# Performance work log

Hardware: AMD Instinct MI355X
Metric: run time of the kernel (lower is better)

## Reference

```python
import math
import jax, jax.numpy as jnp
from jax import lax

D_MODEL = 1024
BATCH = 8
SEQ = 2048
DEPTH = 2

D_S5 = 256
S5_GROUP = 16
S5_GROUPS = D_S5 // S5_GROUP
S5_STATE = 64
D_RG = 256
RG_BLOCKS = 8
RG_BLOCK = D_RG // RG_BLOCKS
RG_CONV = 4
RG_C = 8.0
N_HEADS = 8
N_KV_HEADS = 2
HEAD_DIM = 64
D_ATTN = N_HEADS * HEAD_DIM
KV_DIM = N_KV_HEADS * HEAD_DIM
Q_PER_KV = N_HEADS // N_KV_HEADS
IDX_HEADS = 8
IDX_DIM = 64
TOPK_MAX = 256
Q_BLOCK = 128
D_MIX = D_S5 + D_RG + D_ATTN
ROPE_THETA = 10000.0
D_FF = -(-8 * D_MODEL // (3 * 256)) * 256
D_PLE = 256
ALPHA = (2.0 * DEPTH) ** 0.25
BETA = (8.0 * DEPTH) ** -0.25
LN_EPS = 1e-5
IN_SIZES = (D_S5, D_RG, D_RG, D_ATTN, KV_DIM, KV_DIM, IDX_HEADS * IDX_DIM, IDX_DIM, IDX_HEADS)
N_IN = sum(IN_SIZES)


def _split_points():
    pts, acc = [], 0
    for s in IN_SIZES[:-1]:
        acc += s
        pts.append(acc)
    return pts


def layer_norm(x, g, b):
    xf = x.astype(jnp.float32)
    mu = jnp.mean(xf, axis=-1, keepdims=True)
    var = jnp.mean(jnp.square(xf - mu), axis=-1, keepdims=True)
    return ((xf - mu) * lax.rsqrt(var + LN_EPS) * g + b).astype(x.dtype)


def rope_tables(positions, dim):
    inv = ROPE_THETA ** (-jnp.arange(0, dim, 2, dtype=jnp.float32) / dim)
    ang = positions.astype(jnp.float32)[..., None] * inv
    return jnp.cos(ang)[:, :, None, :], jnp.sin(ang)[:, :, None, :]


def rope(x, cos, sin):
    cos = cos.astype(x.dtype)
    sin = sin.astype(x.dtype)
    x1, x2 = jnp.split(x, 2, axis=-1)
    return jnp.concatenate([x1 * cos - x2 * sin, x2 * cos + x1 * sin], axis=-1)


def _complex_linear_combine(e1, e2):
    a1r, a1i, b1r, b1i = e1
    a2r, a2i, b2r, b2i = e2
    ar = a2r * a1r - a2i * a1i
    ai = a2r * a1i + a2i * a1r
    br = a2r * b1r - a2i * b1i + b2r
    bi = a2r * b1i + a2i * b1r + b2i
    return ar, ai, br, bi


def _real_linear_combine(e1, e2):
    a1, b1 = e1
    a2, b2 = e2
    return a2 * a1, a2 * b1 + b2


def s5_mixer(u, lam_re, lam_im, log_step, b_re, b_im, c_re, c_im, d_skip, w_glu, b_glu):
    bsz, L, _ = u.shape
    uf = u.astype(jnp.float32)
    ug = uf.reshape(bsz, L, S5_GROUPS, S5_GROUP)
    lr = lam_re.astype(jnp.float32)
    li = lam_im.astype(jnp.float32)
    step = jnp.exp(log_step.astype(jnp.float32))[:, None]
    mag = jnp.exp(lr * step)
    ar = mag * jnp.cos(li * step)
    ai = mag * jnp.sin(li * step)
    den = lr * lr + li * li
    nr, ni = ar - 1.0, ai
    cr = (nr * lr + ni * li) / den
    ci = (ni * lr - nr * li) / den
    br = b_re.astype(jnp.float32)
    bi = b_im.astype(jnp.float32)
    bbr = cr[..., None] * br - ci[..., None] * bi
    bbi = cr[..., None] * bi + ci[..., None] * br
    bu_r = jnp.einsum('blgc,gpc->blgp', ug, bbr)
    bu_i = jnp.einsum('blgc,gpc->blgp', ug, bbi)
    a_r = jnp.broadcast_to(ar, bu_r.shape)
    a_i = jnp.broadcast_to(ai, bu_r.shape)
    _, _, xr, xi = lax.associative_scan(_complex_linear_combine, (a_r, a_i, bu_r, bu_i), axis=1)
    y = (jnp.einsum('blgp,gcp->blgc', xr, c_re.astype(jnp.float32))
         - jnp.einsum('blgp,gcp->blgc', xi, c_im.astype(jnp.float32)))
    y = y.reshape(bsz, L, D_S5) + d_skip.astype(jnp.float32) * uf
    y = jax.nn.gelu(y)
    y = y * jax.nn.sigmoid(y @ w_glu.astype(jnp.float32) + b_glu.astype(jnp.float32))
    return y.astype(u.dtype)


def rglru_mixer(xr, gate, conv_w, conv_b, wa, ba, wx, bx, lam):
    bsz, L, _ = xr.shape
    xpad = jnp.pad(xr, ((0, 0), (RG_CONV - 1, 0), (0, 0)))
    xc = conv_b
    for k in range(RG_CONV):
        xc = xc + conv_w[k] * xpad[:, k:k + L]
    xb = xc.reshape(bsz, L, RG_BLOCKS, RG_BLOCK)
    r = jax.nn.sigmoid(jnp.einsum('blhi,hij->blhj', xb, wa).reshape(bsz, L, D_RG) + ba)
    ig = jax.nn.sigmoid(jnp.einsum('blhi,hij->blhj', xb, wx).reshape(bsz, L, D_RG) + bx)
    log_a = -RG_C * r.astype(jnp.float32) * jax.nn.softplus(-lam.astype(jnp.float32))
    a = jnp.exp(log_a)
    mult = jnp.sqrt(-jnp.expm1(2.0 * log_a))
    bvals = mult * (ig * xc).astype(jnp.float32)
    _, h = lax.associative_scan(_real_linear_combine, (a, bvals), axis=1)
    return h.astype(xr.dtype) * jax.nn.gelu(gate)


def dsa_mixer(q, k, v, qi, ki, wi, positions):
    bsz, L, _ = q.shape
    q = q.reshape(bsz, L, N_HEADS, HEAD_DIM)
    k = k.reshape(bsz, L, N_KV_HEADS, HEAD_DIM)
    v = v.reshape(bsz, L, N_KV_HEADS, HEAD_DIM)
    qi = qi.reshape(bsz, L, IDX_HEADS, IDX_DIM)
    cos, sin = rope_tables(positions, HEAD_DIM)
    q = rope(q, cos, sin)
    k = rope(k, cos, sin)
    qi = rope(qi, cos, sin)
    ki = rope(ki[:, :, None, :], cos, sin)[:, :, 0]
    top = min(TOPK_MAX, L // 4)
    nblk = L // Q_BLOCK
    q_b = q.reshape(bsz, nblk, Q_BLOCK, N_KV_HEADS, Q_PER_KV, HEAD_DIM).transpose(1, 0, 2, 3, 4, 5)
    qi_b = qi.reshape(bsz, nblk, Q_BLOCK, IDX_HEADS, IDX_DIM).transpose(1, 0, 2, 3, 4)
    wi_b = wi.reshape(bsz, nblk, Q_BLOCK, IDX_HEADS).transpose(1, 0, 2, 3)
    key_pos = jnp.arange(L)
    idx_scale = (IDX_HEADS * IDX_DIM) ** -0.5
    att_scale = HEAD_DIM ** -0.5

    def block(args):
        blk, qb, qib, wib = args
        t = blk * Q_BLOCK + jnp.arange(Q_BLOCK)
        causal = key_pos[None, :] <= t[:, None]
        rel = jax.nn.relu(jnp.einsum('bthd,bsd->bths', qib, ki).astype(jnp.float32))
        score = jnp.einsum('bths,bth->bts', rel, wib.astype(jnp.float32)) * idx_scale
        score = jnp.where(causal[None], score, -jnp.inf)
        _, idx = lax.top_k(score, top)
        valid = idx <= t[None, :, None]
        k_sel = jax.vmap(lambda kk, ii: kk[ii])(k, idx)
        v_sel = jax.vmap(lambda vv, ii: vv[ii])(v, idx)
        logits = jnp.einsum('btgrd,btkgd->btgrk', qb, k_sel).astype(jnp.float32) * att_scale
        logits = jnp.where(valid[:, :, None, None, :], logits, -jnp.inf)
        probs = jax.nn.softmax(logits, axis=-1).astype(v.dtype)
        o = jnp.einsum('btgrk,btkgd->btgrd', probs, v_sel)
        return o.reshape(bsz, Q_BLOCK, D_ATTN)

    out = lax.map(block, (jnp.arange(nblk), q_b, qi_b, wi_b))
    return out.transpose(1, 0, 2, 3).reshape(bsz, L, D_ATTN)


def setup_inputs(seed: int = 0) -> dict:
    key = jax.random.key(seed)
    ks = iter(jax.random.split(key, 48))
    f32 = jnp.float32

    def nrm(shape, scale):
        return scale * jax.random.normal(next(ks), shape, f32)

    x = nrm((BATCH, SEQ, D_MODEL), 1.0)
    p = nrm((DEPTH, BATCH, SEQ, D_PLE), 1.0)
    offs = jax.random.randint(next(ks), (BATCH, 1), 0, 4096, dtype=jnp.int32)
    positions = (offs + jnp.arange(SEQ, dtype=jnp.int32)[None, :]).astype(jnp.int32)
    ln_emb_g = 1.0 + nrm((D_MODEL,), 0.02)
    ln_emb_b = nrm((D_MODEL,), 0.02)
    w_in = nrm((DEPTH, D_MODEL, N_IN), D_MODEL ** -0.5)
    s5_lam_re = -0.5 + nrm((DEPTH, S5_GROUPS, S5_STATE), 0.01)
    s5_lam_im = math.pi * jnp.arange(S5_STATE, dtype=f32) + nrm((DEPTH, S5_GROUPS, S5_STATE), 0.01)
    s5_log_step = jax.random.uniform(next(ks), (DEPTH, S5_GROUPS), f32, math.log(1e-3), math.log(1e-1))
    s5_b_re = nrm((DEPTH, S5_GROUPS, S5_STATE, S5_GROUP), (2 * S5_GROUP) ** -0.5)
    s5_b_im = nrm((DEPTH, S5_GROUPS, S5_STATE, S5_GROUP), (2 * S5_GROUP) ** -0.5)
    s5_c_re = nrm((DEPTH, S5_GROUPS, S5_GROUP, S5_STATE), S5_STATE ** -0.5)
    s5_c_im = nrm((DEPTH, S5_GROUPS, S5_GROUP, S5_STATE), S5_STATE ** -0.5)
    s5_d = nrm((DEPTH, D_S5), 1.0)
    s5_w_glu = nrm((DEPTH, D_S5, D_S5), D_S5 ** -0.5)
    s5_b_glu = nrm((DEPTH, D_S5), 0.02)
    rg_conv_w = nrm((DEPTH, RG_CONV, D_RG), RG_CONV ** -0.5)
    rg_conv_b = nrm((DEPTH, D_RG), 0.02)
    rg_wa = nrm((DEPTH, RG_BLOCKS, RG_BLOCK, RG_BLOCK), RG_BLOCK ** -0.5)
    rg_ba = nrm((DEPTH, D_RG), 0.02)
    rg_wx = nrm((DEPTH, RG_BLOCKS, RG_BLOCK, RG_BLOCK), RG_BLOCK ** -0.5)
    rg_bx = nrm((DEPTH, D_RG), 0.02)
    a_c = jax.random.uniform(next(ks), (DEPTH, D_RG), f32, 0.9, 0.999)
    a0 = a_c ** (1.0 / RG_C)
    rg_lam = jnp.log(a0) - jnp.log1p(-a0)
    w_out = nrm((DEPTH, D_MIX, D_MODEL), BETA * D_MIX ** -0.5)
    ln1_g = 1.0 + nrm((DEPTH, D_MODEL), 0.02)
    ln1_b = nrm((DEPTH, D_MODEL), 0.02)
    ffn_w_up = nrm((DEPTH, D_MODEL, 2 * D_FF), D_MODEL ** -0.5)
    ffn_w_down = nrm((DEPTH, D_FF, D_MODEL), BETA * D_FF ** -0.5)
    ple_w_gate = nrm((DEPTH, D_MODEL, D_MODEL), D_MODEL ** -0.5)
    ple_w_proj = nrm((DEPTH, D_PLE, D_MODEL), BETA * D_PLE ** -0.5)
    ln2_g = 1.0 + nrm((DEPTH, D_MODEL), 0.02)
    ln2_b = nrm((DEPTH, D_MODEL), 0.02)
    return {
        "x": x, "p": p, "positions": positions,
        "ln_emb_g": ln_emb_g, "ln_emb_b": ln_emb_b, "w_in": w_in,
        "s5_lam_re": s5_lam_re, "s5_lam_im": s5_lam_im, "s5_log_step": s5_log_step,
        "s5_b_re": s5_b_re, "s5_b_im": s5_b_im, "s5_c_re": s5_c_re, "s5_c_im": s5_c_im,
        "s5_d": s5_d, "s5_w_glu": s5_w_glu, "s5_b_glu": s5_b_glu,
        "rg_conv_w": rg_conv_w, "rg_conv_b": rg_conv_b, "rg_wa": rg_wa, "rg_ba": rg_ba,
        "rg_wx": rg_wx, "rg_bx": rg_bx, "rg_lam": rg_lam,
        "w_out": w_out, "ln1_g": ln1_g, "ln1_b": ln1_b,
        "ffn_w_up": ffn_w_up, "ffn_w_down": ffn_w_down,
        "ple_w_gate": ple_w_gate, "ple_w_proj": ple_w_proj,
        "ln2_g": ln2_g, "ln2_b": ln2_b,
    }


def reference(x, p, positions, ln_emb_g, ln_emb_b, w_in,
              s5_lam_re, s5_lam_im, s5_log_step, s5_b_re, s5_b_im, s5_c_re, s5_c_im,
              s5_d, s5_w_glu, s5_b_glu,
              rg_conv_w, rg_conv_b, rg_wa, rg_ba, rg_wx, rg_bx, rg_lam,
              w_out, ln1_g, ln1_b, ffn_w_up, ffn_w_down, ple_w_gate, ple_w_proj,
              ln2_g, ln2_b):
    pts = _split_points()
    h = layer_norm(x, ln_emb_g, ln_emb_b)
    for i in range(DEPTH):
        proj = h @ w_in[i]
        u_s5, x_rg, g_rg, q, k, v, qi, ki, wi = jnp.split(proj, pts, axis=-1)
        y_s5 = s5_mixer(u_s5, s5_lam_re[i], s5_lam_im[i], s5_log_step[i], s5_b_re[i], s5_b_im[i],
                        s5_c_re[i], s5_c_im[i], s5_d[i], s5_w_glu[i], s5_b_glu[i])
        y_rg = rglru_mixer(x_rg, g_rg, rg_conv_w[i], rg_conv_b[i], rg_wa[i], rg_ba[i],
                           rg_wx[i], rg_bx[i], rg_lam[i])
        y_at = dsa_mixer(q, k, v, qi, ki, wi, positions)
        mix = jnp.concatenate([y_s5, y_rg, y_at], axis=-1) @ w_out[i]
        h = layer_norm(ALPHA * h + mix, ln1_g[i], ln1_b[i])
# ... rest of the reference not shown
```

## Files before the change

### kernel.hip

```cpp
#include <hip/hip_runtime.h>
#include <hip/hip_cooperative_groups.h>
#include <cstdio>
#include <cstdint>
namespace cg = cooperative_groups;
namespace pg8 {
#define PG8_LAS __attribute__((address_space(3)))
typedef unsigned short bf16_t;
typedef short bf16x8 __attribute__((ext_vector_type(8)));
typedef float f32x4 __attribute__((ext_vector_type(4)));
typedef unsigned u32x4 __attribute__((ext_vector_type(4)));
constexpr int BM = 256, BK = 64, HALF = 128, HTB = HALF * BK * 2  , STAGE_BYTES = 8 * HTB, NXCD = 8, WGM = 8;

__host__ __device__ __forceinline__ int lds_byte(int r, int c) { const int st = (r >> 4) * 2 + (c >> 5), rr = r & 15, cc = c & 31, ob = rr * 64 + cc * 2; return st * 1024 + (ob ^ (((ob >> 9) & 1) << 5)); }
__host__ __device__ __forceinline__ void stage_rc(int b, int& R, int& C) { const int st = b / 1024, sb = b % 1024, swz = sb ^ (((sb >> 9) & 1) << 5); R = (st >> 1) * 16 + swz / 64; C = (st & 1) * 32 + (swz % 64) / 2; }
__host__ __device__ __forceinline__ int perm32(int rho) { const int n = rho >> 4, i = rho & 15; return 8 * (i >> 2) + 4 * n + (i & 3); }

struct Unit { int pm, pn; };
struct Gemm { const bf16_t* A; const bf16_t* Bt; int M, N, K; };

struct StaticOrder {
    int nM, nN, nwg, G, c;
    __host__ __device__ void init(int M, int N, int G_, int c_) { nM = M / BM; nN = N / BM; nwg = nM * nN; G = G_; c = c_; }
    __host__ __device__ bool next(int i, Unit& u) const {
        const long L = (long)i * G + c; if (L >= nwg) return false;
// ... 393 lines not shown
    const int gw = c.bid * NWAVES + c.wave, NGW = c.G * NWAVES;
    const int gt = c.bid * NTHREADS + c.tid, NGT = c.G * NTHREADS;
    {
        LAS float* scr = (LAS float*)(c.lds + c.wave * 16384);
        constexpr int I_IN = 16 * (N_INP / 32), I_OUT = 16 * 32, I_UP = 16 * (NUP / 32), I_DOWN = (DFF / 64) * 32, I_GATE = 16 * 32, I_PP = 4 * 32, I_GLU = 4 * 8;
        constexpr int I_LAYER = I_IN + I_OUT + I_UP + I_DOWN + I_GATE + I_PP + I_GLU;
        for (int it = gw; it < DEPTH * I_LAYER; it += NGW) {
            const int L = it / I_LAYER; int r = it % I_LAYER; unsigned char* wl = c.ws + WS_W + (size_t)L * W_LAYER;
            if (r < I_IN) { transpose_item(INF_(5, float) + (size_t)L * D * N_IN, D, N_IN, (bf16_t*)(wl + OW_IN), 1, scr, r, N_INP / 32, c.lane); continue; } r -= I_IN;
            if (r < I_OUT) { transpose_item(INF_(23, float) + (size_t)L * D * D, D, D, (bf16_t*)(wl + OW_OUT), 0, scr, r, 32, c.lane); continue; } r -= I_OUT;
            if (r < I_UP) { transpose_item(INF_(26, float) + (size_t)L * D * NUP, D, NUP, (bf16_t*)(wl + OW_UP), 2, scr, r, NUP / 32, c.lane); continue; } r -= I_UP;
            if (r < I_DOWN) { transpose_item(INF_(27, float) + (size_t)L * DFF * D, DFF, D, (bf16_t*)(wl + OW_DOWN), 0, scr, r, 32, c.lane); continue; } r -= I_DOWN;
            if (r < I_GATE) { transpose_item(INF_(28, float) + (size_t)L * D * D, D, D, (bf16_t*)(wl + OW_GATE), 0, scr, r, 32, c.lane); continue; } r -= I_GATE;
            if (r < I_PP) { transpose_item(INF_(29, float) + (size_t)L * 256 * D, 256, D, (bf16_t*)(wl + OW_PPROJ), 0, scr, r, 32, c.lane); continue; } r -= I_PP;
            transpose_item(INF_(14, float) + (size_t)L * 256 * 256, 256, 256, (bf16_t*)(wl + OW_GLU), 0, scr, r, 8, c.lane);
        }
    }
    {
        float* ROPE = (float*)(c.ws + WS_ROPE); const int* pos = INF_(2, int);
        for (int e = gt; e < M * 32; e += NGT) { const int m = e >> 5, i = e & 31;
            const float inv = (float)pow(10000.0, -(double)i / 32.0); const float ang = (float)pos[m] * inv;
            ROPE[(size_t)m * 64 + i] = (float)cos((double)ang); ROPE[(size_t)m * 64 + 32 + i] = (float)sin((double)ang); }
    }
    {
        const float* x = INF_(0, float); float* H = c.a->out; bf16_t* HN = (bf16_t*)(c.ws + WS_HN);
        for (int m = gw; m < M; m += NGW) ln_row(x + (size_t)m * D, INF_(3, float), INF_(4, float), H + (size_t)m * D, HN + (size_t)m * D, c.lane);
    }
    for (int e = gt; e < DEPTH * 1024; e += NGT) {
        const int L = e >> 10, gp = e & 1023, g = gp >> 6, p = gp & 63; unsigned char* tb = c.ws + WS_TAB + (size_t)L * TAB_LAYER;
        const double lr = INF_(6, float)[L * 1024 + gp], li = INF_(7, float)[L * 1024 + gp], st = exp((double)INF_(8, float)[L * 16 + g]);
        const double mag = exp(lr * st), ar = mag * cos(li * st), ai = mag * sin(li * st);
        const double mag64 = exp(64.0 * lr * st), ar64 = mag64 * cos(64.0 * li * st), ai64 = mag64 * sin(64.0 * li * st);
        ((f32x4*)(tb + TAB_LAM))[gp] = (f32x4){(float)ar, (float)ai, (float)ar64, (float)ai64};
        const double den = lr * lr + li * li, nr = ar - 1.0, ni = ai, cr = (nr * lr + ni * li) / den, ci = (ni * lr - nr * li) / den;
        const float* bre = INF_(9, float) + ((size_t)L * 1024 + gp) * 16; const float* bim = INF_(10, float) + ((size_t)L * 1024 + gp) * 16;
        float* BBR = (float*)(tb + TAB_BBR); float* BBI = (float*)(tb + TAB_BBI);
        for (int q = 0; q < 16; ++q) { const double br = bre[q], bi = bim[q]; BBR[(g * 16 + q) * 64 + p] = (float)(cr * br - ci * bi); BBI[(g * 16 + q) * 64 + p] = (float)(cr * bi + ci * br); }
        const float* cre = INF_(11, float) + (size_t)L * 16384 + g * 1024; const float* cim = INF_(12, float) + (size_t)L * 16384 + g * 1024;
        unsigned* CM = (unsigned*)(tb + TAB_CM);
        for (int co = 0; co < 16; ++co) CM[(g * 16 + co) * 64 + p] = pkbf(cre[co * 64 + p], -cim[co * 64 + p]);
    }
    for (int e = gt; e < DEPTH * 256; e += NGT) { const int L = e >> 8, j = e & 255; const float lam = INF_(22, float)[e];
        ((float*)(c.ws + WS_TAB + (size_t)L * TAB_LAYER + TAB_SP))[j] = (float)log1p(exp(-(double)lam)); }
    {
        const f32x4* p4 = (const f32x4*)INF_(1, float); u32x4* pb = (u32x4*)(c.ws + WS_PB);
        for (int e = gt; e < DEPTH * M * 256 / 8; e += NGT) { const f32x4 a = p4[2 * e], b = p4[2 * e + 1]; pb[e] = (u32x4){pkbf(a[0], a[1]), pkbf(a[2], a[3]), pkbf(b[0], b[1]), pkbf(b[2], b[3])}; }
    }
}

struct S5State { float bbr[2][16], bbi[2][16], ar[2], ai[2], xr[2], xi[2]; };
__device__ __forceinline__ void s5_load_params(const Ctx& c, int L, S5State& S) {
    const unsigned char* tb = c.ws + WS_TAB + (size_t)L * TAB_LAYER;
    unsigned lo_ = (unsigned)c.lane * 4u; asm volatile("" : "+v"(lo_));
#pragma unroll
    for (int s = 0; s < 2; ++s) { const int g = 2 * c.wave + s; const f32x4 lm = ((const f32x4*)(tb + TAB_LAM))[g * 64 + c.lane]; S.ar[s] = lm[0]; S.ai[s] = lm[1];
        const unsigned char* pr = tb + TAB_BBR + (size_t)g * 4096 + lo_; const unsigned char* pi = tb + TAB_BBI + (size_t)g * 4096 + lo_;
#pragma unroll
        for (int q = 0; q < 16; ++q) { S.bbr[s][q] = *(const float*)(pr + q * 256); S.bbi[s][q] = *(const float*)(pi + q * 256); } }
}
__device__ __forceinline__ void s5_load_u(const Ctx& c, int chunk) {
    const u32x4* src = (const u32x4*)(c.ws + WS_U + (size_t)chunk * 64 * 512);
#pragma unroll
    for (int i = 0; i < 4; ++i) *(LAS u32x4*)(c.lds + (c.tid + i * 512) * 16) = src[c.tid + i * 512];
}
__device__ __forceinline__ void s5_step(const Ctx& c, S5State& S, int t) {
#pragma unroll
    for (int s = 0; s < 2; ++s) { const int g = 2 * c.wave + s;
        const u32x4 ua = *(const LAS u32x4*)(c.lds + t * 512 + g * 32), ub = *(const LAS u32x4*)(c.lds + t * 512 + g * 32 + 16);
        float uu[16];
#pragma unroll
        for (int q = 0; q < 4; ++q) { uu[2 * q] = bflo(ua[q]); uu[2 * q + 1] = bfhi(ua[q]); uu[8 + 2 * q] = bflo(ub[q]); uu[8 + 2 * q + 1] = bfhi(ub[q]); }
        float br = 0.f, bi = 0.f;
#pragma unroll
        for (int q = 0; q < 16; ++q) { br = fmaf(S.bbr[s][q], uu[q], br); bi = fmaf(S.bbi[s][q], uu[q], bi); }
        const float nr = S.ar[s] * S.xr[s] - S.ai[s] * S.xi[s] + br, ni = S.ar[s] * S.xi[s] + S.ai[s] * S.xr[s] + bi;
        S.xr[s] = nr; S.xi[s] = ni; }
}
__device__ __forceinline__ void s5_pass1_unit(const Ctx& c, int L, int chunk) {
    S5State S; s5_load_params(c, L, S); s5_load_u(c, chunk);
    S.xr[0] = S.xi[0] = S.xr[1] = S.xi[1] = 0.f;
    __syncthreads();
#pragma unroll 1
    for (int t = 0; t < 64; ++t) s5_step(c, S, t);
    f32x2_t* out = (f32x2_t*)(c.ws + WS_S5S) + (size_t)chunk * 1024;
#pragma unroll
    for (int s = 0; s < 2; ++s) out[(2 * c.wave + s) * 64 + c.lane] = (f32x2_t){S.xr[s], S.xi[s]};
    __syncthreads();
}
constexpr int S5_YP = 32768, S5_YP_STRIDE = 264, S5_XS = S5_YP + 64 * S5_YP_STRIDE * 2;
static_assert(S5_XS + 8 * 8192 <= LDS_BYTES, "s5 lds");
__device__ __forceinline__ void s5_pass2_unit(const Ctx& c, int L, int chunk) {
    const unsigned char* tb = c.ws + WS_TAB + (size_t)L * TAB_LAYER;
    S5State S; s5_load_params(c, L, S); s5_load_u(c, chunk);
    int lane = c.lane; asm volatile("" : "+v"(lane));
    const int w = c.wave, fr = lane & 15, fq = lane >> 4;
    {
        const int cs = chunk & 31; const f32x2_t* sp = (const f32x2_t*)(c.ws + WS_S5S) + (size_t)(chunk - cs) * 1024;
#pragma unroll
        for (int s = 0; s < 2; ++s) { const int gp = (2 * w + s) * 64 + lane; const f32x4 lm = ((const f32x4*)(tb + TAB_LAM))[gp]; float xr = 0.f, xi = 0.f;
            for (int k = 0; k < cs; ++k) { const f32x2_t sv = sp[(size_t)k * 1024 + gp]; const float nr = lm[2] * xr - lm[3] * xi + sv[0], ni = lm[2] * xi + lm[3] * xr + sv[1]; xr = nr; xi = ni; }
            S.xr[s] = xr; S.xi[s] = xi; }
    }
    const unsigned char* cmp = tb + TAB_CM + ((size_t)((2 * w) * 16 + fr) * 128 + 8 * fq) * 2;
    const float* dsk = INF_(13, float) + L * 256;
    float dk[2]; dk[0] = dsk[(2 * w) * 16 + fr]; dk[1] = dsk[(2 * w + 1) * 16 + fr];
    __syncthreads();
    LAS unsigned char* xs = c.lds + S5_XS + w * 8192;
#pragma unroll 1
    for (int sb = 0; sb < 4; ++sb) {
#pragma unroll 1
        for (int tt = 0; tt < 16; ++tt) {
            s5_step(c, S, sb * 16 + tt);
#pragma unroll
            for (int s = 0; s < 2; ++s) *(LAS unsigned*)(xs + (tt * 2 + s) * 256 + lane * 4) = pkbf(S.xr[s], S.xi[s]);
        }
#pragma unroll
        for (int s = 0; s < 2; ++s) {
            f32x4 acc = {0.f, 0.f, 0.f, 0.f};
#pragma unroll
            for (int ks = 0; ks < 4; ++ks) { const bf16x8 af = *(const LAS bf16x8*)(xs + (fr * 2 + s) * 256 + (32 * ks + 8 * fq) * 2);
                const bf16x8 cmf = *(const bf16x8*)(cmp + s * 4096 + ks * 64);
                acc = __builtin_amdgcn_mfma_f32_16x16x32_bf16(af, cmf, acc, 0, 0, 0); }
            const int g = 2 * w + s;
#pragma unroll
            for (int i = 0; i < 4; ++i) { const int t = sb * 16 + 4 * fq + i; const float uv = bf2f(*(const LAS unsigned short*)(c.lds + t * 512 + (g * 16 + fr) * 2));
                const float y = gelu_tanh(acc[i] + dk[s] * uv);
                *(LAS unsigned short*)(c.lds + S5_YP + (t * S5_YP_STRIDE + g * 16 + fr) * 2) = (unsigned short)(pkbf(y, 0.f) & 0xffffu); }
        }
    }
    __syncthreads();
    {
        const bf16_t* GT = (const bf16_t*)(c.ws + WS_W + (size_t)L * W_LAYER + OW_GLU);
        f32x4 z[4][2];
#pragma unroll
        for (int tb_ = 0; tb_ < 4; ++tb_) { z[tb_][0] = (f32x4){0.f, 0.f, 0.f, 0.f}; z[tb_][1] = (f32x4){0.f, 0.f, 0.f, 0.f}; }
#pragma unroll 1
        for (int ks = 0; ks < 8; ++ks) {
            bf16x8 bfr[2];
#pragma unroll
            for (int nt = 0; nt < 2; ++nt) bfr[nt] = *(const bf16x8*)(GT + (size_t)(32 * w + 16 * nt + fr) * 256 + 32 * ks + 8 * fq);
#pragma unroll
            for (int tb_ = 0; tb_ < 4; ++tb_) { const bf16x8 af = *(const LAS bf16x8*)(c.lds + S5_YP + ((16 * tb_ + fr) * S5_YP_STRIDE + 32 * ks + 8 * fq) * 2);
#pragma unroll
                for (int nt = 0; nt < 2; ++nt) z[tb_][nt] = __builtin_amdgcn_mfma_f32_16x16x32_bf16(af, bfr[nt], z[tb_][nt], 0, 0, 0); }
        }
        const float* bg = INF_(15, float) + L * 256; bf16_t* Y = (bf16_t*)(c.ws + WS_Y);
#pragma unroll
        for (int nt = 0; nt < 2; ++nt) { const int n = 32 * w + 16 * nt + fr; const float bgn = bg[n];
#pragma unroll
            for (int tb_ = 0; tb_ < 4; ++tb_)
#pragma unroll
                for (int i = 0; i < 4; ++i) { const int t = 16 * tb_ + 4 * fq + i; const float yp = bf2f(*(const LAS unsigned short*)(c.lds + S5_YP + (t * S5_YP_STRIDE + n) * 2));
                    Y[(size_t)(chunk * 64 + t) * D + n] = (bf16_t)(pkbf(yp * sigmoidf_(z[tb_][nt][i] + bgn), 0.f) & 0xffffu); } }
    }
    __syncthreads();
}

__device__ __forceinline__ void rg_pass1_unit(const Ctx& c, int L, int u) {
    int tid_ = c.tid; asm volatile("" : "+v"(tid_));
    const int j = tid_ & 255, half = tid_ >> 8, m0 = u * 64, tl0 = half * 32;
    const float* X = (const float*)(c.ws + WS_XRG);
    const float* cw = INF_(16, float) + L * 1024; const float cb = INF_(17, float)[L * 256 + j];
    const float w0 = cw[j], w1 = cw[256 + j], w2 = cw[512 + j], w3 = cw[768 + j];
    LAS float* xc = (LAS float*)c.lds;
    {
        const int mm = m0 + tl0; const bool seq_start = ((mm & 2047) == 0);
        float x0 = seq_start ? 0.f : X[(size_t)(mm - 3) * 256 + j], x1 = seq_start ? 0.f : X[(size_t)(mm - 2) * 256 + j], x2 = seq_start ? 0.f : X[(size_t)(mm - 1) * 256 + j];
        for (int t = 0; t < 32; ++t) { const float x3 = X[(size_t)(mm + t) * 256 + j]; xc[(tl0 + t) * 256 + j] = cb + w0 * x0 + w1 * x1 + w2 * x2 + w3 * x3; x0 = x1; x1 = x2; x2 = x3; }
    }
    const int hb = j >> 5, jj = j & 31;
    float wa[32], wx[32];
    { const float* WA = INF_(18, float) + (size_t)L * 8192 + hb * 1024; const float* WX = INF_(20, float) + (size_t)L * 8192 + hb * 1024;
#pragma unroll
      for (int i = 0; i < 32; ++i) { wa[i] = WA[i * 32 + jj]; wx[i] = WX[i * 32 + jj]; } }
    const float ba = INF_(19, float)[L * 256 + j], bx = INF_(21, float)[L * 256 + j];
    const float sp = ((const float*)(c.ws + WS_TAB + (size_t)L * TAB_LAYER + TAB_SP))[j];
    float* RA = (float*)(c.ws + WS_RA); float* RB = (float*)(c.ws + WS_RB);
    __syncthreads();
    for (int t = 0; t < 32; ++t) { const int tl = tl0 + t; float ra = ba, rx = bx;
#pragma unroll
        for (int i4 = 0; i4 < 8; ++i4) { const f32x4 xv = *(const LAS f32x4*)(xc + tl * 256 + hb * 32 + 4 * i4);
#pragma unroll
            for (int q = 0; q < 4; ++q) { ra = fmaf(xv[q], wa[4 * i4 + q], ra); rx = fmaf(xv[q], wx[4 * i4 + q], rx); } }
        const float r = sigmoidf_(ra), ig = sigmoidf_(rx), xcv = xc[tl * 256 + j];
        const float log_a = -8.0f * r * sp, a = expf(log_a), mult = sqrtf(-expm1f(2.0f * log_a));
        RA[(size_t)(m0 + tl) * 256 + j] = a; RB[(size_t)(m0 + tl) * 256 + j] = mult * (ig * xcv); }
    __syncthreads();
}
__device__ __forceinline__ void rg_scan_unit(const Ctx& c, int u) {
    int tid_ = c.tid; asm volatile("" : "+v"(tid_));
    const int b = u >> 3, hb = u & 7, jj = tid_ & 31, seg = tid_ >> 5, j = hb * 32 + jj;
    const float* RA = (const float*)(c.ws + WS_RA) + (size_t)(b * 2048 + seg * 128) * 256 + j; const float* RB = (const float*)(c.ws + WS_RB) + (size_t)(b * 2048 + seg * 128) * 256 + j;
    float A = 1.f, Hh = 0.f;
#pragma unroll 8
    for (int t = 0; t < 128; ++t) { const float a = RA[(size_t)t * 256], bv = RB[(size_t)t * 256]; Hh = fmaf(a, Hh, bv); A *= a; }
    LAS float* ex = (LAS float*)c.lds;
    ex[(seg * 32 + jj) * 2] = A; ex[(seg * 32 + jj) * 2 + 1] = Hh;
    __syncthreads();
    float h = 0.f;
    for (int s = 0; s < seg; ++s) h = fmaf(ex[(s * 32 + jj) * 2], h, ex[(s * 32 + jj) * 2 + 1]);
    const bf16_t* G = (const bf16_t*)(c.ws + WS_GRG) + (size_t)(b * 2048 + seg * 128) * 256 + j; bf16_t* Y = (bf16_t*)(c.ws + WS_Y) + (size_t)(b * 2048 + seg * 128) * D + 256 + j;
#pragma unroll 8
    for (int t = 0; t < 128; ++t) { const float a = RA[(size_t)t * 256], bv = RB[(size_t)t * 256]; h = fmaf(a, h, bv);
        Y[(size_t)t * D] = (bf16_t)(pkbf(h * gelu_tanh(bf2f(G[(size_t)t * 256])), 0.f) & 0xffffu); }
    __syncthreads();
}

constexpr int IDX_STRIDE = 2064;
static_assert(16 * IDX_STRIDE * 4 <= LDS_BYTES, "indexer lds");
template <int NR>
__device__ __forceinline__ void select_row(const LAS float* row, int nk, int lane, unsigned* selrow) {
    float v[NR];
#pragma unroll
    for (int r = 0; r < NR; ++r) { const int idx = 64 * r + lane; v[r] = idx < nk ? row[idx] : -INFINITY; }
    float mx = -INFINITY, mn = INFINITY;
#pragma unroll
    for (int r = 0; r < NR; ++r) { mx = fmaxf(mx, v[r]); mn = fminf(mn, v[r] == -INFINITY ? INFINITY : v[r]); }
    mx = wave_max(mx); mn = wave_min(mn);
    float lo = mn, hi = mx, thr = 0.f; bool tie = false; int cgt = 0;
    {
        int ch = 0;
#pragma unroll
        for (int r = 0; r < NR; ++r) ch += (v[r] >= hi) ? 1 : 0;
        ch = wave_sum_i(ch);
        if (ch >= 256) { tie = true; lo = hi; cgt = 0; }
        else {
            cgt = ch;
            for (;;) {
                const float mid = lo + 0.5f * (hi - lo);
                if (!(mid > lo) || !(mid < hi)) { tie = true; break; }
                int cm = 0;
#pragma unroll
                for (int r = 0; r < NR; ++r) cm += (v[r] >= mid) ? 1 : 0;
                cm = wave_sum_i(cm);
                if (cm == 256) { thr = mid; break; }
                if (cm > 256) lo = mid; else { hi = mid; cgt = cm; }
            }
        }
    }
    unsigned long long mine = 0ull;
    if (!tie) {
#pragma unroll
        for (int r = 0; r < NR; ++r) { const unsigned long long mk = __ballot(v[r] >= thr); if (lane == r) mine = mk; }
    } else {
        int need = 256 - cgt, base = 0;
#pragma unroll
        for (int r = 0; r < NR; ++r) { const unsigned long long tm = __ballot(v[r] == lo); const int rank = base + __builtin_popcountll(tm & ((1ull << lane) - 1ull));
            const unsigned long long mk = __ballot(v[r] > lo || (v[r] == lo && rank < need)); base += __builtin_popcountll(tm); if (lane == r) mine = mk; }
    }
    if (lane < 32) *(unsigned long long*)(selrow + 2 * lane) = mine;
}
__device__ __forceinline__ void idx_unit(const Ctx& c, int b, int qt) {
    int lane = c.lane; asm volatile("" : "+v"(lane));
    const int w = c.wave, fr = lane & 15, fq = lane >> 4, t0 = 16 * qt, nkb = qt + 1, nk = t0 + 16;
    const size_t mb = (size_t)b * 2048;
    const bf16_t* QI = (const bf16_t*)(c.ws + WS_QI); const bf16_t* KI = (const bf16_t*)(c.ws + WS_KI); const float* WI = (const float*)(c.ws + WS_WI);
    bf16x8 af[4][2][2]; float wt[4][8];
#pragma unroll
    for (int G = 0; G < 4; ++G) {
#pragma unroll
        for (int hl = 0; hl < 2; ++hl)
#pragma unroll
            for (int ks = 0; ks < 2; ++ks) af[G][hl][ks] = *(const bf16x8*)(QI + (mb + t0 + 4 * G + (fr >> 2)) * 512 + 64 * (4 * hl + (fr & 3)) + 32 * ks + 8 * fq);
#pragma unroll
        for (int h = 0; h < 8; ++h) wt[G][h] = WI[(mb + t0 + 4 * G + fq) * 8 + h] * IDX_SCALE;
    }
    LAS float* sc = (LAS float*)c.lds;
    for (int kb = w; kb < nkb; kb += 8) {
        bf16x8 bfr[2];
#pragma unroll
        for (int ks = 0; ks < 2; ++ks) bfr[ks] = *(const bf16x8*)(KI + (mb + 16 * kb + fr) * 64 + 32 * ks + 8 * fq);
        const int key = 16 * kb + fr;
#pragma unroll
        for (int G = 0; G < 4; ++G) {
            f32x4 lo = {0.f, 0.f, 0.f, 0.f}, hi = {0.f, 0.f, 0.f, 0.f};
            lo = __builtin_amdgcn_mfma_f32_16x16x32_bf16(af[G][0][0], bfr[0], lo, 0, 0, 0); lo = __builtin_amdgcn_mfma_f32_16x16x32_bf16(af[G][0][1], bfr[1], lo, 0, 0, 0);
            hi = __builtin_amdgcn_mfma_f32_16x16x32_bf16(af[G][1][0], bfr[0], hi, 0, 0, 0); hi = __builtin_amdgcn_mfma_f32_16x16x32_bf16(af[G][1][1], bfr[1], hi, 0, 0, 0);
            float s = 0.f;
#pragma unroll
            for (int i = 0; i < 4; ++i) { s = fmaf(fmaxf(lo[i], 0.f), wt[G][i], s); s = fmaf(fmaxf(hi[i], 0.f), wt[G][4 + i], s); }
            const int q = 4 * G + fq;
            if (key > t0 + q) s = -INFINITY;
            sc[q * IDX_STRIDE + key] = s;
        }
    }
    __syncthreads();
    unsigned* SEL = (unsigned*)(c.ws + WS_SEL);
    const int nr = (nk + 63) >> 6;
#pragma unroll
    for (int qq = 0; qq < 2; ++qq) { const int q = 2 * w + qq; unsigned* selrow = SEL + (mb + t0 + q) * 64; const LAS float* row = sc + q * IDX_STRIDE;
        if (nr <= 8) select_row<8>(row, nk, lane, selrow); else if (nr <= 16) select_row<16>(row, nk, lane, selrow);
        else if (nr <= 24) select_row<24>(row, nk, lane, selrow); else select_row<32>(row, nk, lane, selrow); }
    __syncthreads();
}
__device__ __forceinline__ void maskfill_unit(const Ctx& c, int b, int qt) {
#pragma unroll
    for (int qq = 0; qq < 2; ++qq) { const int t = 16 * qt + 2 * c.wave + qq; unsigned* selrow = (unsigned*)(c.ws + WS_SEL) + ((size_t)b * 2048 + t) * 64;
        if (c.lane < 32) { const int k0 = 64 * c.lane; unsigned long long mk = 0ull; if (k0 + 63 <= t) mk = ~0ull; else if (k0 <= t) mk = (1ull << (t - k0 + 1)) - 1ull;
            *(unsigned long long*)(selrow + 2 * c.lane) = mk; } }
}

__device__ __forceinline__ void attn_unit(const Ctx& c, int b, int g, int qb) {
    int lane = c.lane; asm volatile("" : "+v"(lane));
    const int w = c.wave, r32 = lane & 31, hh = lane >> 5, head = 4 * g + (w & 3), tq0 = 64 * qb + 32 * (w >> 2), tq = tq0 + r32;
    const size_t mb = (size_t)b * 2048;
    const bf16_t* Q = (const bf16_t*)(c.ws + WS_Q); const bf16_t* KB = (const bf16_t*)(c.ws + WS_KB); const bf16_t* VT = (const bf16_t*)(c.ws + WS_VT) + (size_t)(b * 2 + g) * 64 * 2048;
    const unsigned* SEL = (const unsigned*)(c.ws + WS_SEL) + (mb + tq) * 64;
    bf16x8 qf[4];
#pragma unroll
    for (int ks = 0; ks < 4; ++ks) qf[ks] = *(const bf16x8*)(Q + (mb + tq) * 512 + 64 * head + 16 * ks + 8 * hh);
    f32x16 o0 = {}, o1 = {}; float mrun = -1e30f, lrun = 0.f;
    const int ntiles = (tq0 >> 5) + 1;
    for (int kt = 0; kt < ntiles; ++kt) {
        f32x16 s = {};
#pragma unroll
        for (int ks = 0; ks < 4; ++ks) { const bf16x8 kf = *(const bf16x8*)(KB + (mb + 32 * kt + r32) * 128 + 64 * g + 16 * ks + 8 * hh);
            s = __builtin_amdgcn_mfma_f32_32x32x16_bf16(kf, qf[ks], s, 0, 0, 0); }
        const unsigned mw = SEL[kt];
        float rmax = -INFINITY;
#pragma unroll
        for (int i = 0; i < 16; ++i) { const int kl = (i & 3) + 8 * (i >> 2) + 4 * hh; if (!((mw >> kl) & 1u)) s[i] = -INFINITY; rmax = fmaxf(rmax, s[i]); }
        rmax = xhalf_max(rmax);
        const float mnew = fmaxf(mrun, rmax), alpha = exp2f(mrun - mnew);
        float rs = 0.f; float p[16];
#pragma unroll
        for (int i = 0; i < 16; ++i) { p[i] = exp2f(s[i] - mnew); rs += p[i]; }
        rs = xhalf_sum(rs);
        lrun = lrun * alpha + rs; mrun = mnew;
#pragma unroll
        for (int i = 0; i < 16; ++i) { o0[i] *= alpha; o1[i] *= alpha; }
#pragma unroll
        for (int sN = 0; sN < 2; ++sN) {
            bf16x8 pf;
            { const unsigned a0 = pkbf(p[8 * sN + 0], p[8 * sN + 1]), a1 = pkbf(p[8 * sN + 2], p[8 * sN + 3]), a2 = pkbf(p[8 * sN + 4], p[8 * sN + 5]), a3 = pkbf(p[8 * sN + 6], p[8 * sN + 7]);
              const u32x4 pw = {a0, a1, a2, a3}; pf = __builtin_bit_cast(bf16x8, pw); }
#pragma unroll
            for (int dt = 0; dt < 2; ++dt) {
                const bf16_t* vp = VT + (size_t)(32 * dt + r32) * 2048 + 32 * kt + 16 * sN + 4 * hh;
                const u32x2 va = *(const u32x2*)vp, vb = *(const u32x2*)(vp + 8);
                const u32x4 vw = {va[0], va[1], vb[0], vb[1]}; const bf16x8 vf = __builtin_bit_cast(bf16x8, vw);
                if (dt == 0) o0 = __builtin_amdgcn_mfma_f32_32x32x16_bf16(vf, pf, o0, 0, 0, 0); else o1 = __builtin_amdgcn_mfma_f32_32x32x16_bf16(vf, pf, o1, 0, 0, 0);
            }
        }
    }
    const float rl = 1.0f / lrun;
    bf16_t* Y = (bf16_t*)(c.ws + WS_Y) + (mb + tq) * D + 512 + 64 * head;
#pragma unroll
    for (int i4 = 0; i4 < 4; ++i4) { const int d = 8 * i4 + 4 * hh;
        *(u32x2*)(Y + d) = (u32x2){pkbf(o0[4 * i4] * rl, o0[4 * i4 + 1] * rl), pkbf(o0[4 * i4 + 2] * rl, o0[4 * i4 + 3] * rl)};
        *(u32x2*)(Y + 32 + d) = (u32x2){pkbf(o1[4 * i4] * rl, o1[4 * i4 + 1] * rl), pkbf(o1[4 * i4 + 2] * rl, o1[4 * i4 + 3] * rl)}; }
}

template <class Epi>
__device__ __forceinline__ void run_gemm(const Ctx& c, const bf16_t* A, const bf16_t* Bt, int N, int K, const Epi& E) {
    asm volatile("" : "+s"(K));
    pg8::Gemm g{A, Bt, M, N, K}; pg8::StaticOrder S; S.init(M, N, c.G, c.bid);
    pg8::gemm_phase<Epi, pg8::StaticOrder, true, true>(c.lds, g, S, E);
}

#ifndef DIS
#define DIS 0
#endif
template <int S>
__device__ __forceinline__ void run_stage(const Ctx& c, int L) {
    if constexpr ((DIS >> S) & 1) return;
    unsigned char* ws = c.ws; unsigned char* wl = ws + WS_W + (size_t)L * W_LAYER; float* H = c.a->out; bf16_t* HN = (bf16_t*)(ws + WS_HN);
    if constexpr (S == 10) { prologue(c); }
    if constexpr (S == 0) {
        EpiProj E{(bf16_t*)(ws + WS_U), (bf16_t*)(ws + WS_GRG), (bf16_t*)(ws + WS_Q), (bf16_t*)(ws + WS_KB), (bf16_t*)(ws + WS_VT), (bf16_t*)(ws + WS_QI), (bf16_t*)(ws + WS_KI),
                  (float*)(ws + WS_XRG), (float*)(ws + WS_WI), (const float*)(ws + WS_ROPE)};
        run_gemm(c, HN, (const bf16_t*)(wl + OW_IN), N_INP, D, E);
    }
    if constexpr (S == 1) {
        for (int u = c.bid; u < 1536; u += c.G) {
            if (u < 896) idx_unit(c, u & 7, 127 - (u >> 3));
            else if (u < 1024) maskfill_unit(c, (u - 896) & 7, (u - 896) >> 3);
            else if (u < 1280) s5_pass1_unit(c, L, u - 1024);
            else rg_pass1_unit(c, L, u - 1280);
        }
    }
    if constexpr (S == 2) {
        for (int u = c.bid; u < 832; u += c.G) {
            if (u < 512) { const int r = u >> 4, inner = u & 15; attn_unit(c, inner >> 1, inner & 1, u < 256 ? 31 - r : r - 16); }
            else if (u < 768) s5_pass2_unit(c, L, u - 512);
            else rg_scan_unit(c, u - 768);
        }
    }
    if constexpr (S == 3) { EpiResid E{H}; run_gemm(c, (const bf16_t*)(ws + WS_Y), (const bf16_t*)(wl + OW_OUT), D, D, E); }
    if constexpr (S == 4) ln_pass(c, H, INF_(24, float) + L * D, INF_(25, float) + L * D, HN);
    if constexpr (S == 5) { EpiStoreBf16 E{(bf16_t*)(ws + WS_Y), D}; run_gemm(c, (const bf16_t*)(ws + WS_PB) + (size_t)L * M * 256, (const bf16_t*)(wl + OW_PPROJ), D, 256, E); }
    if constexpr (S == 6) { EpiSwiglu E{(bf16_t*)(ws + WS_ACT)}; run_gemm(c, HN, (const bf16_t*)(wl + OW_UP), NUP, D, E); }
    if constexpr (S == 7) { EpiPle E{(bf16_t*)(ws + WS_Y)}; run_gemm(c, HN, (const bf16_t*)(wl + OW_GATE), D, D, E); }
    if constexpr (S == 8) { EpiDown E{H, (const bf16_t*)(ws + WS_Y)}; run_gemm(c, (const bf16_t*)(ws + WS_ACT), (const bf16_t*)(wl + OW_DOWN), D, DFF, E); }
    if constexpr (S == 9) ln_pass(c, H, INF_(30, float) + L * D, INF_(31, float) + L * D, HN);
}
constexpr int N_GROUPS = 1 + 8 * DEPTH;
#define GAS __attribute__((address_space(1)))
constexpr size_t WS_CTL = 0, CTL_ZERO_BYTES = 1 * MiB;
constexpr int CW_BAR = 4096;
constexpr int MISC_OFF = 143360;
static_assert(MISC_OFF + 64 <= LDS_BYTES && 16 * IDX_STRIDE * 4 <= MISC_OFF, "lds map");
#define XB_TMO      128
#define XB_XCNT(j)  (256  + 64 * (j))
#define XB_XSUB(j)  (1280 + 64 * (j))
#define XB_XGEN(j)  (2304 + 64 * (j))
#define XB_TOP      3328
#define XB_TOPGEN   3392
#define XCD_BAR_WORDS 3456
#define XB_SPIN_CAP (1u << 18)

__device__ __forceinline__ unsigned xb_ld(unsigned* p)              { return __hip_atomic_load(p, __ATOMIC_RELAXED, __HIP_MEMORY_SCOPE_AGENT); }
__device__ __forceinline__ unsigned xb_add(unsigned* p, unsigned v) { return __hip_atomic_fetch_add(p, v, __ATOMIC_RELAXED, __HIP_MEMORY_SCOPE_AGENT); }
__device__ __forceinline__ unsigned xb_xcc_id() { return (unsigned)__builtin_amdgcn_s_getreg((3 << 11) | 20) & 0xFu; }
#define XB_SPIN(cond, bar) do { unsigned _sp = 0; while (cond) { __builtin_amdgcn_s_sleep(1); \
    if ((++_sp & 255u) == 0u) { if (xb_ld(&(bar)[XB_TMO])) break; if (_sp > XB_SPIN_CAP) { atomicAdd(&(bar)[XB_TMO], 1u); break; } } } } while (0)

struct XcdBarrier {
    unsigned* bar; unsigned x;
    volatile LAS unsigned* st;
};

__device__ __forceinline__ XcdBarrier xcd_barrier_post(unsigned* bar, volatile LAS unsigned* st) {
    XcdBarrier b; b.bar = bar; b.x = xb_xcc_id(); b.st = st;
    if (threadIdx.x == 0) (void)xb_add(&bar[XB_XCNT(b.x)], 1u);
    return b;
}
__device__ __forceinline__ void xcd_barrier_complete(unsigned* bar, unsigned x, unsigned& nloc, unsigned& nx) {
    const unsigned G = gridDim.x * gridDim.y * gridDim.z;
    unsigned sum, cnt, mine, sp = 0u;
    for (;;) {
        sum = 0u; cnt = 0u; mine = 0u;
#pragma unroll
        for (unsigned j = 0; j < 16; ++j) { const unsigned c = xb_ld(&bar[XB_XCNT(j)]); sum += c; cnt += (c > 0u) ? 1u : 0u; mine = (j == x) ? c : mine; }
        if (sum == G) break;
        __builtin_amdgcn_s_sleep(1);
        if ((++sp & 255u) == 0u) { if (xb_ld(&bar[XB_TMO])) break; if (sp > XB_SPIN_CAP) { atomicAdd(&bar[XB_TMO], 1u); break; } }
    }
    nloc = mine > 0u ? mine : 1u; nx = cnt > 0u ? cnt : 1u;
}

__device__ __forceinline__ void xcd_barrier(const XcdBarrier& b) {
    asm volatile("s_waitcnt vmcnt(0)" ::: "memory");
    __syncthreads();
    if (threadIdx.x == 0) {
        unsigned* bar = b.bar;
        __builtin_amdgcn_s_waitcnt(0);
        unsigned nloc = b.st[0], nx = b.st[1];
        if (nloc == 0u) { xcd_barrier_complete(bar, b.x, nloc, nx); b.st[0] = nloc; b.st[1] = nx; }
        const unsigned old = xb_add(&bar[XB_XSUB(b.x)], 1u);
        const unsigned gen = old / nloc;
        if (old + 1u == (gen + 1u) * nloc) {
            __builtin_amdgcn_fence(__ATOMIC_RELEASE, "agent");
            asm volatile("s_waitcnt vmcnt(0)" ::: "memory");
            const unsigned og = xb_add(&bar[XB_TOP], 1u);
            const unsigned tg = og / nx;
            if (og + 1u == (tg + 1u) * nx) xb_add(&bar[XB_TOPGEN], 1u);
            else XB_SPIN(xb_ld(&bar[XB_TOPGEN]) == tg, bar);
            __builtin_amdgcn_fence(__ATOMIC_ACQUIRE, "agent");
            xb_add(&bar[XB_XGEN(b.x)], 1u);
            asm volatile("s_waitcnt vmcnt(0)" ::: "memory");
        } else {
            XB_SPIN(xb_ld(&bar[XB_XGEN(b.x)]) == gen, bar);
            __builtin_amdgcn_fence(__ATOMIC_ACQUIRE, "agent");
            asm volatile("s_waitcnt vmcnt(0)" ::: "memory");
        }
    }
    __syncthreads();
}

#define MK_CTX() Ctx c; c.lds = (LAS unsigned char*)lds_raw; c.ldsg = lds_raw; \
        { unsigned long long kp = (unsigned long long)__builtin_amdgcn_kernarg_segment_ptr(); asm volatile("" : "+s"(kp)); c.a = (KArgs)kp; } \
        c.ws = c.a->ws; { int t = threadIdx.x; asm volatile("" : "+v"(t)); c.tid = t; } \
        c.lane = c.tid & 63; c.wave = __builtin_amdgcn_readfirstlane(c.tid >> 6); c.bid = blockIdx.x; c.G = gridDim.x;
#define MK_GROUP(k, body) do { if (lo <= (k) && (k) < hi) { { MK_CTX(); body; } if ((k) + 1 < hi) { if ((k) == 0) grid.sync(); else xcd_barrier(bar); } } } while (0)
__global__ void __launch_bounds__(NTHREADS, 2) fwd_kernel(Args args) {
    extern __shared__ __attribute__((aligned(16))) unsigned char lds_raw[];
    cg::grid_group grid = cg::this_grid();
    const int lo = args.ph_lo, hi = args.ph_hi;
    if (threadIdx.x < 16) ((LAS unsigned*)(lds_raw + MISC_OFF))[threadIdx.x] = 0u;
    __syncthreads();
    XcdBarrier bar; bar.bar = nullptr; bar.x = 0; bar.st = nullptr;
    if (hi - lo > 1) bar = xcd_barrier_post((unsigned*)(args.ws + WS_CTL) + CW_BAR, (volatile LAS unsigned*)((LAS unsigned char*)lds_raw + MISC_OFF));
    MK_GROUP(0, run_stage<10>(c, 0));
#pragma unroll
    for (int L = 0; L < DEPTH; ++L) {
        const int k0 = 1 + 8 * L;
        MK_GROUP(k0 + 0, run_stage<0>(c, L));
        MK_GROUP(k0 + 1, run_stage<1>(c, L));
        MK_GROUP(k0 + 2, run_stage<2>(c, L));
        MK_GROUP(k0 + 3, run_stage<3>(c, L));
        MK_GROUP(k0 + 4, run_stage<4>(c, L));
        MK_GROUP(k0 + 5, run_stage<5>(c, L); run_stage<6>(c, L));
        MK_GROUP(k0 + 6, run_stage<7>(c, L); run_stage<8>(c, L));
        MK_GROUP(k0 + 7, run_stage<9>(c, L));
    }
}
#ifndef MK_PER_PHASE
#define MK_PER_PHASE 0
#endif
extern "C" void kernel_launch(void* const* d_in, const int* in_sizes, int n_in, void* d_out, int out_size, void* d_ws, size_t ws_size, hipStream_t stream) {
    static int grid = 0;
    if (grid == 0) {
        if (n_in != 32 || out_size != M * D || ws_size < WS_END) { fprintf(stderr, "kernel_launch: unexpected shapes (n_in %d out %d ws %zu)\n", n_in, out_size, ws_size); grid = -1; return; }
        int dev = 0, cus = 0, per_cu = 0;
        (void)hipGetDevice(&dev); (void)hipDeviceGetAttribute(&cus, hipDeviceAttributeMultiprocessorCount, dev);
        (void)hipFuncSetAttribute((const void*)fwd_kernel, hipFuncAttributeMaxDynamicSharedMemorySize, LDS_BYTES);
        (void)hipOccupancyMaxActiveBlocksPerMultiprocessor(&per_cu, (const void*)fwd_kernel, NTHREADS, LDS_BYTES);
        if (per_cu < 1) { fprintf(stderr, "kernel_launch: occupancy query says %d blocks/CU\n", per_cu); }
        (void)hipGetLastError();
        grid = cus;
    }
    if (grid < 0) return;
    Args a{};
    for (int i = 0; i < 32; ++i) a.in[i] = d_in[i];
    a.out = (float*)d_out; a.ws = (unsigned char*)d_ws;
#if MK_PER_PHASE
    for (int ph = 0; ph < N_GROUPS; ++ph) { a.ph_lo = ph; a.ph_hi = ph + 1; hipLaunchKernelGGL(fwd_kernel, dim3(grid), dim3(NTHREADS), LDS_BYTES, stream, a); }
#else
    a.ph_lo = 0; a.ph_hi = N_GROUPS;
    if (hipMemsetAsync((char*)d_ws + WS_CTL, 0, CTL_ZERO_BYTES, stream) != hipSuccess) { fprintf(stderr, "kernel_launch: memset failed\n"); return; }
    void* kargs[] = {&a};
    hipError_t e = hipLaunchCooperativeKernel((const void*)fwd_kernel, dim3(grid), dim3(NTHREADS), kargs, LDS_BYTES, stream);
    if (e != hipSuccess) fprintf(stderr, "cooperative launch failed: %s (grid %d)\n", hipGetErrorString(e), grid);
#endif
}
```

Measured before the change: 2.431 ms.

## Stage K/V tiles through double-buffered swizzled LDS in sparse attention

The attention unit now loads 64-key K and V tiles cooperatively into swizzled, double-buffered LDS. All waves of the block share each tile and the next tile is prefetched while the current one is computed. Before, every wave read K and the transposed V directly from global memory with scattered loads. Each key step now covers 64 keys, using two score MFMAs and a 64-bit mask word, which halves loop iterations but adds a block-wide barrier per tile and extra LDS use. Debug repeat macros are also added around two stages; they default to one repeat.

```diff
diff --git a/kernel.hip b/kernel.hip
--- a/kernel.hip
+++ b/kernel.hip
@@ -719,51 +719,76 @@
 
 __device__ __forceinline__ void attn_unit(const Ctx& c, int b, int g, int qb) {
     int lane = c.lane; asm volatile("" : "+v"(lane));
-    const int w = c.wave, r32 = lane & 31, hh = lane >> 5, head = 4 * g + (w & 3), tq0 = 64 * qb + 32 * (w >> 2), tq = tq0 + r32;
+    int tid = c.tid; asm volatile("" : "+v"(tid));
+    const int w = c.wave, r32 = lane & 31, h5 = lane >> 5, head = 4 * g + (w & 3), tq0 = 64 * qb + 32 * (w >> 2), tq = tq0 + r32;
     const size_t mb = (size_t)b * 2048;
-    const bf16_t* Q = (const bf16_t*)(c.ws + WS_Q); const bf16_t* KB = (const bf16_t*)(c.ws + WS_KB); const bf16_t* VT = (const bf16_t*)(c.ws + WS_VT) + (size_t)(b * 2 + g) * 64 * 2048;
-    const unsigned* SEL = (const unsigned*)(c.ws + WS_SEL) + (mb + tq) * 64;
+    const bf16_t* Q = (const bf16_t*)(c.ws + WS_Q);
+    const bf16_t* Kg = (const bf16_t*)(c.ws + WS_KB) + (mb + (tid >> 3)) * 128 + 64 * g + 8 * (tid & 7);
+    const bf16_t* Vg = (const bf16_t*)(c.ws + WS_VT) + ((size_t)(b * 2 + g) * 64 + (tid >> 3)) * 2048 + 8 * (tid & 7);
+    const unsigned long long* SELq = (const unsigned long long*)((const unsigned*)(c.ws + WS_SEL) + (mb + tq) * 64);
+    const int srow = tid >> 3, sch = tid & 7;
+    const int kdst = srow * 128 + ((sch ^ ((srow >> 1) & 7)) << 4);
+    const int vdst = 8192 + srow * 128 + ((sch ^ ((srow >> 2) & 7)) << 4); const bool vswap = (srow >> 1) & 1;
+    const int xk = (r32 >> 1) & 7, xv = (r32 >> 1) & 15;
+    int koff[4], voff[8];
+#pragma unroll
+    for (int ks = 0; ks < 4; ++ks) koff[ks] = r32 * 128 + (((2 * ks + h5) ^ xk) << 4);
+#pragma unroll
+    for (int s = 0; s < 4; ++s) { voff[2 * s] = 8192 + r32 * 128 + (((4 * s + h5) ^ xv) << 3); voff[2 * s + 1] = 8192 + r32 * 128 + (((4 * s + 2 + h5) ^ xv) << 3); }
     bf16x8 qf[4];
 #pragma unroll
-    for (int ks = 0; ks < 4; ++ks) qf[ks] = *(const bf16x8*)(Q + (mb + tq) * 512 + 64 * head + 16 * ks + 8 * hh);
+    for (int ks = 0; ks < 4; ++ks) qf[ks] = *(const bf16x8*)(Q + (mb + tq) * 512 + 64 * head + 16 * ks + 8 * h5);
     f32x16 o0 = {}, o1 = {}; float mrun = -1e30f, lrun = 0.f;
-    const int ntiles = (tq0 >> 5) + 1;
-    for (int kt = 0; kt < ntiles; ++kt) {
-        f32x16 s = {};
-#pragma unroll
-        for (int ks = 0; ks < 4; ++ks) { const bf16x8 kf = *(const bf16x8*)(KB + (mb + 32 * kt + r32) * 128 + 64 * g + 16 * ks + 8 * hh);
-            s = __builtin_amdgcn_mfma_f32_32x32x16_bf16(kf, qf[ks], s, 0, 0, 0); }
-        const unsigned mw = SEL[kt];
+    const int NT = qb + 1;
+    u32x4 kreg = *(const u32x4*)Kg, vreg = *(const u32x4*)Vg; unsigned long long mnext = SELq[0];
+    if (vswap) vreg = (u32x4){vreg[2], vreg[3], vreg[0], vreg[1]};
+    *(LAS u32x4*)(c.lds + kdst) = kreg; *(LAS u32x4*)(c.lds + vdst) = vreg;
+    __syncthreads();
+    for (int kt = 0; kt < NT; ++kt) {
+        LAS unsigned char* buf = c.lds + (kt & 1) * 16384;
+        const unsigned long long mw = mnext;
+        if (kt + 1 < NT) { kreg = *(const u32x4*)(Kg + (size_t)(kt + 1) * 64 * 128); vreg = *(const u32x4*)(Vg + (kt + 1) * 64); mnext = SELq[kt + 1]; }
+        f32x16 s0 = {}, s1 = {};
+#pragma unroll
+        for (int ks = 0; ks < 4; ++ks) { const bf16x8 k0 = *(const LAS bf16x8*)(buf + koff[ks]), k1 = *(const LAS bf16x8*)(buf + 4096 + koff[ks]);
+            s0 = __builtin_amdgcn_mfma_f32_32x32x16_bf16(k0, qf[ks], s0, 0, 0, 0); s1 = __builtin_amdgcn_mfma_f32_32x32x16_bf16(k1, qf[ks], s1, 0, 0, 0); }
+        const unsigned mlo = (unsigned)mw, mhi = (unsigned)(mw >> 32);
         float rmax = -INFINITY;
 #pragma unroll
-        for (int i = 0; i < 16; ++i) { const int kl = (i & 3) + 8 * (i >> 2) + 4 * hh; if (!((mw >> kl) & 1u)) s[i] = -INFINITY; rmax = fmaxf(rmax, s[i]); }
+        for (int i = 0; i < 16; ++i) { const int kl = (i & 3) + 8 * (i >> 2) + 4 * h5;
+            if (!((mlo >> kl) & 1u)) s0[i] = -INFINITY; if (!((mhi >> kl) & 1u)) s1[i] = -INFINITY; rmax = fmaxf(rmax, fmaxf(s0[i], s1[i])); }
         rmax = xhalf_max(rmax);
         const float mnew = fmaxf(mrun, rmax), alpha = exp2f(mrun - mnew);
-        float rs = 0.f; float p[16];
-#pragma unroll
-        for (int i = 0; i < 16; ++i) { p[i] = exp2f(s[i] - mnew); rs += p[i]; }
+        float rs = 0.f;
+#pragma unroll
+        for (int i = 0; i < 16; ++i) { s0[i] = exp2f(s0[i] - mnew); s1[i] = exp2f(s1[i] - mnew); rs += s0[i] + s1[i]; }
         rs = xhalf_sum(rs);
         lrun = lrun * alpha + rs; mrun = mnew;
 #pragma unroll
         for (int i = 0; i < 16; ++i) { o0[i] *= alpha; o1[i] *= alpha; }
 #pragma unroll
-        for (int sN = 0; sN < 2; ++sN) {
+        for (int s = 0; s < 4; ++s) {
             bf16x8 pf;
-            { const unsigned a0 = pkbf(p[8 * sN + 0], p[8 * sN + 1]), a1 = pkbf(p[8 * sN + 2], p[8 * sN + 3]), a2 = pkbf(p[8 * sN + 4], p[8 * sN + 5]), a3 = pkbf(p[8 * sN + 6], p[8 * sN + 7]);
-              const u32x4 pw = {a0, a1, a2, a3}; pf = __builtin_bit_cast(bf16x8, pw); }
+            { const int o8 = 8 * (s & 1);
+              const u32x4 pw = (s < 2) ? (u32x4){pkbf(s0[o8 + 0], s0[o8 + 1]), pkbf(s0[o8 + 2], s0[o8 + 3]), pkbf(s0[o8 + 4], s0[o8 + 5]), pkbf(s0[o8 + 6], s0[o8 + 7])}
+                                       : (u32x4){pkbf(s1[o8 + 0], s1[o8 + 1]), pkbf(s1[o8 + 2], s1[o8 + 3]), pkbf(s1[o8 + 4], s1[o8 + 5]), pkbf(s1[o8 + 6], s1[o8 + 7])};
+              pf = __builtin_bit_cast(bf16x8, pw); }
 #pragma unroll
             for (int dt = 0; dt < 2; ++dt) {
-                const bf16_t* vp = VT + (size_t)(32 * dt + r32) * 2048 + 32 * kt + 16 * sN + 4 * hh;
-                const u32x2 va = *(const u32x2*)vp, vb = *(const u32x2*)(vp + 8);
+                const u32x2 va = *(const LAS u32x2*)(buf + dt * 4096 + voff[2 * s]), vb = *(const LAS u32x2*)(buf + dt * 4096 + voff[2 * s + 1]);
                 const u32x4 vw = {va[0], va[1], vb[0], vb[1]}; const bf16x8 vf = __builtin_bit_cast(bf16x8, vw);
                 if (dt == 0) o0 = __builtin_amdgcn_mfma_f32_32x32x16_bf16(vf, pf, o0, 0, 0, 0); else o1 = __builtin_amdgcn_mfma_f32_32x32x16_bf16(vf, pf, o1, 0, 0, 0);
             }
         }
+        if (kt + 1 < NT) { LAS unsigned char* nb = c.lds + ((kt + 1) & 1) * 16384;
+            if (vswap) vreg = (u32x4){vreg[2], vreg[3], vreg[0], vreg[1]};
+            *(LAS u32x4*)(nb + kdst) = kreg; *(LAS u32x4*)(nb + vdst) = vreg; }
+        __syncthreads();
     }
     const float rl = 1.0f / lrun;
     bf16_t* Y = (bf16_t*)(c.ws + WS_Y) + (mb + tq) * D + 512 + 64 * head;
 #pragma unroll
-    for (int i4 = 0; i4 < 4; ++i4) { const int d = 8 * i4 + 4 * hh;
+    for (int i4 = 0; i4 < 4; ++i4) { const int d = 8 * i4 + 4 * h5;
         *(u32x2*)(Y + d) = (u32x2){pkbf(o0[4 * i4] * rl, o0[4 * i4 + 1] * rl), pkbf(o0[4 * i4 + 2] * rl, o0[4 * i4 + 3] * rl)};
         *(u32x2*)(Y + 32 + d) = (u32x2){pkbf(o1[4 * i4] * rl, o1[4 * i4 + 1] * rl), pkbf(o1[4 * i4 + 2] * rl, o1[4 * i4 + 3] * rl)}; }
 }
@@ -885,6 +910,12 @@
     __syncthreads();
 }
 
+#ifndef REP_M1
+#define REP_M1 1
+#endif
+#ifndef REP_M2
+#define REP_M2 1
+#endif
 #define MK_CTX() Ctx c; c.lds = (LAS unsigned char*)lds_raw; c.ldsg = lds_raw; \
         { unsigned long long kp = (unsigned long long)__builtin_amdgcn_kernarg_segment_ptr(); asm volatile("" : "+s"(kp)); c.a = (KArgs)kp; } \
         c.ws = c.a->ws; { int t = threadIdx.x; asm volatile("" : "+v"(t)); c.tid = t; } \
@@ -903,8 +934,8 @@
     for (int L = 0; L < DEPTH; ++L) {
         const int k0 = 1 + 8 * L;
         MK_GROUP(k0 + 0, run_stage<0>(c, L));
-        MK_GROUP(k0 + 1, run_stage<1>(c, L));
-        MK_GROUP(k0 + 2, run_stage<2>(c, L));
+        MK_GROUP(k0 + 1, for (int rep_ = 0; rep_ < REP_M1; ++rep_) run_stage<1>(c, L));
+        MK_GROUP(k0 + 2, for (int rep_ = 0; rep_ < REP_M2; ++rep_) run_stage<2>(c, L));
         MK_GROUP(k0 + 3, run_stage<3>(c, L));
         MK_GROUP(k0 + 4, run_stage<4>(c, L));
         MK_GROUP(k0 + 5, run_stage<5>(c, L); run_stage<6>(c, L));
```

After: 2.207 ms. 9.2% less time.
